# Kernel optimization log

Measured on AMD Instinct MI355X. Metric: run time of the kernel, lower is better.

Reference implementation:

```python
"""Hybrid bidirectional encoder trunk (DEPTH layers) with parallel head groups.

Each layer: h = RMSNorm_pre(x); one combined input projection of h is partitioned into
  [pool input u | pool gate zp | q | k | v | attention gate za];
  head group A: multi-scale centred pooling mixer (4 channel groups, windows 2/4/8/16,
    cumulative-sum means minus the token, per-group linear map, per-channel scale), gated by silu(zp);
  head group B: bidirectional differential attention (4 heads, two softmax maps per head,
    rotary positions, learned lambda, per-head RMSNorm, (1 - lambda_init) scaling), gated by silu(za);
  the two group outputs are concatenated and mapped by one output projection;
  x = x + RMSNorm_post(out).
The same parameter arrays process two request groups:
  x_prompt (BATCH, SEQ, D_MODEL) -> y_prompt (BATCH, SEQ, D_MODEL)
  x_sample (DEC_BATCH, DEC_SEQ, D_MODEL) -> y_sample (DEC_BATCH, DEC_SEQ, D_MODEL)
"""
import math
import jax, jax.numpy as jnp
from jax import lax

D_MODEL = 1024
BATCH = 2
SEQ = 16384
DEPTH = 2
DEC_BATCH = 8
DEC_SEQ = 4096

MIX_WIDTH = D_MODEL
POOL_WIDTH = MIX_WIDTH // 2
ATTN_WIDTH = MIX_WIDTH - POOL_WIDTH
POOL_WINDOWS = (2, 4, 8, 16)
N_POOL_GROUPS = len(POOL_WINDOWS)
POOL_GROUP_DIM = POOL_WIDTH // N_POOL_GROUPS
DIFF_HEAD_DIM = 64
N_HEADS = ATTN_WIDTH // (2 * DIFF_HEAD_DIM)
V_HEAD_DIM = 2 * DIFF_HEAD_DIM
ROPE_THETA = 10000.0
Q_BLOCK = 128
NORM_EPS = 1e-6
SUBLN_EPS = 1e-5
IN_WIDTH = 2 * POOL_WIDTH + 4 * ATTN_WIDTH
SPLIT_POINTS = (POOL_WIDTH, 2 * POOL_WIDTH, 2 * POOL_WIDTH + ATTN_WIDTH,
                2 * POOL_WIDTH + 2 * ATTN_WIDTH, 2 * POOL_WIDTH + 3 * ATTN_WIDTH)


def rms_norm(x, g, eps=NORM_EPS):
    xf = x.astype(jnp.float32)
    y = xf * lax.rsqrt(jnp.mean(xf * xf, axis=-1, keepdims=True) + eps)
    return (y * g.astype(jnp.float32)).astype(x.dtype)


def rope(x, S):
    dh = x.shape[-1]
    pos = jnp.arange(S, dtype=jnp.float32)
    inv_freq = ROPE_THETA ** (-jnp.arange(0, dh, 2, dtype=jnp.float32) / dh)
    ang = pos[:, None] * inv_freq[None, :]
    cos = jnp.concatenate([jnp.cos(ang), jnp.cos(ang)], -1)[None, :, None, None, :].astype(x.dtype)
    sin = jnp.concatenate([jnp.sin(ang), jnp.sin(ang)], -1)[None, :, None, None, :].astype(x.dtype)
    x1, x2 = jnp.split(x, 2, axis=-1)
    return x * cos + jnp.concatenate([-x2, x1], axis=-1) * sin


def multiscale_pool(u, pool_w, pool_scale):
    B, S, _ = u.shape
    uf = u.astype(jnp.float32).reshape(B, S, N_POOL_GROUPS, POOL_GROUP_DIM)
    cs = jnp.concatenate([jnp.zeros((B, 1, N_POOL_GROUPS, POOL_GROUP_DIM), jnp.float32),
                          jnp.cumsum(uf, axis=1)], axis=1)
    t = jnp.arange(S)
    means = []
    for g, w in enumerate(POOL_WINDOWS):
        lo = jnp.clip(t - w // 2, 0, S)
        hi = jnp.clip(t - w // 2 + w, 0, S)
        csg = cs[:, :, g]
        s = jnp.take(csg, hi, axis=1) - jnp.take(csg, lo, axis=1)
        means.append(s / (hi - lo).astype(jnp.float32)[None, :, None])
    diff = (jnp.stack(means, axis=2) - uf).astype(u.dtype)
    out = jnp.einsum('bsgc,gcd->bsgd', diff, pool_w).reshape(B, S, POOL_WIDTH)
    return out * pool_scale


def diff_attention(q, k, v, lam, subln_g, lambda_init):
    B, S, H, _, dh = q.shape
    nblk = S // Q_BLOCK
    qb = q.reshape(B, nblk, Q_BLOCK, H, 2, dh).transpose(1, 0, 2, 3, 4, 5)
    scale = dh ** -0.5

    def block(qblk):
        s = jnp.einsum('bqhcd,bkhcd->bhcqk', qblk, k,
                       preferred_element_type=jnp.float32) * scale
        p = jax.nn.softmax(s, axis=-1)
        a = p[:, :, 0] - lam * p[:, :, 1]
        return jnp.einsum('bhqk,bkhe->bqhe', a.astype(v.dtype), v)

    o = lax.map(block, qb)
    o = o.transpose(1, 0, 2, 3, 4).reshape(B, S, H, V_HEAD_DIM)
    o = rms_norm(o, subln_g, SUBLN_EPS) * (1.0 - lambda_init)
    return o.reshape(B, S, ATTN_WIDTH)


def layer(x, l, pre_g, w_in, pool_w, pool_scale, lq1, lk1, lq2, lk2, subln_g, w_out, post_g):
    B, S, _ = x.shape
    h = rms_norm(x, pre_g)
    proj = h @ w_in
    u, zp, q, k, v, za = jnp.split(proj, SPLIT_POINTS, axis=-1)
    pool_out = multiscale_pool(u, pool_w, pool_scale) * jax.nn.silu(zp)
    q = rope(q.reshape(B, S, N_HEADS, 2, DIFF_HEAD_DIM), S)
    k = rope(k.reshape(B, S, N_HEADS, 2, DIFF_HEAD_DIM), S)
    v = v.reshape(B, S, N_HEADS, V_HEAD_DIM)
    lambda_init = 0.8 - 0.6 * math.exp(-0.3 * l)
    lam = (jnp.exp(jnp.sum(lq1.astype(jnp.float32) * lk1.astype(jnp.float32)))
           - jnp.exp(jnp.sum(lq2.astype(jnp.float32) * lk2.astype(jnp.float32)))
           + lambda_init)
    attn_out = diff_attention(q, k, v, lam, subln_g, lambda_init) * jax.nn.silu(za)
    y = jnp.concatenate([pool_out, attn_out], axis=-1) @ w_out
    return x + rms_norm(y, post_g)


def trunk(x, pre_norm_g, w_in, pool_w, pool_scale, lambda_q1, lambda_k1,
          lambda_q2, lambda_k2, subln_g, w_out, post_norm_g):
    for l in range(DEPTH):
        x = layer(x, l, pre_norm_g[l], w_in[l], pool_w[l], pool_scale[l],
                  lambda_q1[l], lambda_k1[l], lambda_q2[l], lambda_k2[l],
                  subln_g[l], w_out[l], post_norm_g[l])
    return x


def setup_inputs(seed: int = 0) -> dict:
    key = jax.random.key(seed)
    ks = jax.random.split(key, 14)
    f32 = jnp.float32
    return {
        "x_prompt": jax.random.normal(ks[0], (BATCH, SEQ, D_MODEL), f32),
        "x_sample": jax.random.normal(ks[1], (DEC_BATCH, DEC_SEQ, D_MODEL), f32),
        "pre_norm_g": 1.0 + 0.02 * jax.random.normal(ks[2], (DEPTH, D_MODEL), f32),
        "w_in": jax.random.normal(ks[3], (DEPTH, D_MODEL, IN_WIDTH), f32) * D_MODEL ** -0.5,
        "pool_w": jax.random.normal(ks[4], (DEPTH, N_POOL_GROUPS, POOL_GROUP_DIM, POOL_GROUP_DIM), f32) * POOL_GROUP_DIM ** -0.5,
        "pool_scale": 1.0 + 0.02 * jax.random.normal(ks[5], (DEPTH, POOL_WIDTH), f32),
        "lambda_q1": 0.1 * jax.random.normal(ks[6], (DEPTH, DIFF_HEAD_DIM), f32),
        "lambda_k1": 0.1 * jax.random.normal(ks[7], (DEPTH, DIFF_HEAD_DIM), f32),
        "lambda_q2": 0.1 * jax.random.normal(ks[8], (DEPTH, DIFF_HEAD_DIM), f32),
        "lambda_k2": 0.1 * jax.random.normal(ks[9], (DEPTH, DIFF_HEAD_DIM), f32),
        "subln_g": 1.0 + 0.02 * jax.random.normal(ks[10], (DEPTH, V_HEAD_DIM), f32),
        "w_out": jax.random.normal(ks[11], (DEPTH, MIX_WIDTH, D_MODEL), f32) * MIX_WIDTH ** -0.5,
        "post_norm_g": 1.0 + 0.02 * jax.random.normal(ks[12], (DEPTH, D_MODEL), f32),
    }


def reference(x_prompt, x_sample, pre_norm_g, w_in, pool_w, pool_scale, lambda_q1, lambda_k1,
              lambda_q2, lambda_k2, subln_g, w_out, post_norm_g):
    y_prompt = trunk(x_prompt, pre_norm_g, w_in, pool_w, pool_scale, lambda_q1, lambda_k1,
                     lambda_q2, lambda_k2, subln_g, w_out, post_norm_g)
    y_sample = trunk(x_sample, pre_norm_g, w_in, pool_w, pool_scale, lambda_q1, lambda_k1,
                     lambda_q2, lambda_k2, subln_g, w_out, post_norm_g)
    return (y_prompt, y_sample)
```

## Files before the change

kernel.hip:

```cpp
#include <hip/hip_runtime.h>
#include <hip/hip_cooperative_groups.h>
#include <cstdio>
#include <cstdint>
namespace cg = cooperative_groups;

#ifndef REP_ATT
#define REP_ATT 0
#endif
#ifndef STAGGER_MAP
#define STAGGER_MAP 1
#endif
#ifndef REP_POST
#define REP_POST 0
#endif
#ifndef REP_GEMM
#define REP_GEMM 0
#endif
#ifndef MK_MULTI
#define MK_MULTI 0
#endif

typedef unsigned short bf16_t;
using bf16x8 = __attribute__((ext_vector_type(8))) short;
using s16x4  = __attribute__((ext_vector_type(4))) short;
// ... 24 lines not shown
__device__ __forceinline__ float bf2f(unsigned short b) { return __uint_as_float(((unsigned)b) << 16); }
__device__ __forceinline__ float bflo(unsigned w) { return __uint_as_float(w << 16); }
__device__ __forceinline__ float bfhi(unsigned w) { return __uint_as_float(w & 0xffff0000u); }
__device__ __forceinline__ bf16_t f2bf(float f) { return (bf16_t)(cvtpk(f, 0.f) & 0xffffu); }
__host__ __device__ __forceinline__ int perm32(int rho) { const int n = rho >> 4, i = rho & 15; return 8 * (i >> 2) + 4 * n + (i & 3); }
__device__ __forceinline__ float silu(float z) { return z * __builtin_amdgcn_rcpf(1.f + __builtin_amdgcn_exp2f(-1.4426950408889634f * z)); }
__device__ __forceinline__ int opaque_tid() { int t = threadIdx.x; asm volatile("" : "+v"(t)); return t; }
__device__ __forceinline__ float wave_sum(float v) {
#pragma unroll
  for (int o = 32; o >= 1; o >>= 1) v += __shfl_xor(v, o);
  return v;
}

__device__ __forceinline__ int src_col_in(int s) {
  const int type = s >> 9, within = s & 511;
  if (type == 0) return 512 + within;
  if (type == 1) return 2560 + within;
  if (type == 5) return 2048 + within;
  const int p = within & 63, wcl = p >> 5, fq = (p >> 3) & 3, n = (p >> 2) & 1, jj = p & 3;
  const int d = wcl * 16 + fq * 4 + jj + 32 * n;
  return (type == 3 ? 1024 : 1536) + (within & ~63) + d;
}

__device__ void phase0(const Params& p, char* shm) {
  const int tid = opaque_tid(), nth = blockDim.x;
  float* tile = (float*)shm;
  float* Wt = tile + 64 * 65 + 32;
  float* Pw = Wt + 64 * 128;
  constexpr int NT_U = DEPTH * 8 * 16, NT_IN = DEPTH * 40 * 16, NT_OUT = DEPTH * 16 * 16;
  for (int it = blockIdx.x; it < NT_U + NT_IN + NT_OUT; it += gridDim.x) {
    __syncthreads();
    if (it < NT_U + NT_IN) {
      int l, n0, k0; const bool isu = it < NT_U;
      if (isu) { l = it / 128; const int r = it % 128; n0 = C_U + (r / 16) * 64; k0 = (r % 16) * 64; }
      else { const int i2 = it - NT_U; l = i2 / 640; const int r = i2 % 640; int nt = r / 16; if (nt >= 16) nt += 8; n0 = nt * 64; k0 = (r % 16) * 64; }
      const float* W = p.w_in + (size_t)l * DM * NPROJ; const float* g = p.pre_g + l * DM;
      if (isu) {
        const int gi = (n0 - C_U) >> 7, d0 = (n0 - C_U) & 127;
        for (int e = tid; e < 64 * 128; e += nth) { const int c = e & 127, kk = e >> 7; Wt[e] = W[(size_t)(k0 + kk) * NPROJ + gi * 128 + c]; }
        for (int e = tid; e < 128 * 64; e += nth) { const int d = e & 63, c = e >> 6; Pw[e] = p.pool_w[((size_t)(l * 4 + gi) * 128 + c) * 128 + d0 + d]; }
        __syncthreads();
        for (int e = tid; e < 4096; e += nth) {
          const int nn = e & 63, kk = e >> 6, nrow = n0 + nn; const int s = (nrow & ~31) + perm32(nrow & 31), dl = s - n0;
          float a = 0.f;
#pragma unroll 8
          for (int c = 0; c < 128; ++c) a = fmaf(Wt[kk * 128 + c], Pw[c * 64 + dl], a);
          tile[kk * 65 + nn] = a * g[k0 + kk];
        }
      } else {
        for (int e = tid; e < 4096; e += nth) {
          const int nn = e & 63, kk = e >> 6, k = k0 + kk, nrow = n0 + nn;
          const int s = (nrow & ~31) + perm32(nrow & 31);
          tile[kk * 65 + nn] = W[(size_t)k * NPROJ + src_col_in(s)] * g[k];
        }
      }
      __syncthreads();
      bf16_t* O = p.WinT + (size_t)l * NPROJ * DM;
      for (int e = tid; e < 4096; e += nth) { const int kk = e & 63, nn = e >> 6; O[(size_t)(n0 + nn) * DM + k0 + kk] = f2bf(tile[kk * 65 + nn]); }
    } else {
      const int it2 = it - NT_U - NT_IN, l = it2 / 256, r = it2 % 256, n0 = (r / 16) * 64, k0 = (r % 16) * 64;
      const float* W = p.w_out + (size_t)l * DM * DM;
      for (int e = tid; e < 4096; e += nth) {
        const int nn = e & 63, kk = e >> 6, nrow = n0 + nn; const int s = (nrow & ~31) + perm32(nrow & 31);
        tile[kk * 65 + nn] = W[(size_t)(k0 + kk) * DM + s];
      }
      __syncthreads();
      bf16_t* O = p.WoutT + (size_t)l * DM * DM;
      for (int e = tid; e < 4096; e += nth) { const int kk = e & 63, nn = e >> 6; O[(size_t)(n0 + nn) * DM + k0 + kk] = f2bf(tile[kk * 65 + nn]); }
    }
  }
  if (blockIdx.x == 0) {
    for (int i = tid; i < XCD_BAR_WORDS; i += nth) p.bar[i] = 0u;
    if (tid < DEPTH * 160) p.kmax2[tid] = 0.f;
    if (tid < 32) { const double c = exp(-(double)tid * (9.210340371976184 / 32.0)) * 0.15915494309189535; const float h = (float)c; p.rope[2 * tid] = h; p.rope[2 * tid + 1] = (float)(c - (double)h); }
    if (tid >= 64 && tid < 64 + 64 * DEPTH) {
      const int l = (tid >> 6) - 1, i = tid & 63;
      float a = p.lq1[l * 64 + i] * p.lk1[l * 64 + i], b = p.lq2[l * 64 + i] * p.lk2[l * 64 + i];
      a = wave_sum(a); b = wave_sum(b);
      const float li = 0.8f - 0.6f * expf(-0.3f * (float)l);
      if (i == 0) p.lam[l] = expf(a) - expf(b) + li;
    }
  }
  const int wid = tid >> 6, lane = tid & 63, nw = nth >> 6;
  for (int row = blockIdx.x * nw + wid; row < T_TOK; row += gridDim.x * nw) {
    const float* xr = row < TP ? p.xp + (size_t)row * DM : p.xs + (size_t)(row - TP) * DM;
    bf16_t* xo = (bf16_t*)p.out + (size_t)row * LDX;
    float ss = 0.f;
#pragma unroll
    for (int i = 0; i < 4; ++i) {
      const f32x4 v = *(const f32x4*)(xr + i * 256 + lane * 4);
      ss += v[0] * v[0] + v[1] * v[1] + v[2] * v[2] + v[3] * v[3];
      u32x2 w = {cvtpk(v[0], v[1]), cvtpk(v[2], v[3])};
      *(u32x2*)(xo + i * 256 + lane * 4) = w;
    }
    ss = wave_sum(ss);
    if (lane == 0) p.rinv[row] = __builtin_amdgcn_rsqf(ss * (1.f / DM) + 1e-6f);
  }
}

namespace gm {
constexpr int BM = 256, BK = 64, HALF = 128, NXCD = 8, WGM = 8, HT = HALF * BK;
__device__ __forceinline__ int lds_byte(int r, int c) { int st = (r >> 4) * 2 + (c >> 5), rr = r & 15, cc = c & 31, ob = rr * 64 + cc * 2; return st * 1024 + (ob ^ (((ob >> 9) & 1) << 5)); }
__device__ __forceinline__ void stage_rc(int b, int& R, int& C) { int st = b / 1024, sb = b % 1024, swz = sb ^ (((sb >> 9) & 1) << 5); R = (st >> 1) * 16 + swz / 64; C = (st & 1) * 32 + (swz % 64) / 2; }

#define LAS __attribute__((address_space(3)))
template <class Epi>
__device__ __forceinline__ void gemm_phase(const bf16_t* __restrict__ A, const int lda, const bf16_t* __restrict__ Bt, const int N, const Epi& E, char* shmc) {
  constexpr int K = 1024, nt = K / BK, HTB = HALF * BK * 2;
  LAS unsigned char* lds = (LAS unsigned char*)shmc;
  const int tid = opaque_tid(), wid = __builtin_amdgcn_readfirstlane(tid >> 6), lane = tid & 63, wr = wid >> 2, wc = wid & 3, fr = lane & 15, fq = lane >> 4;
  unsigned voffA[2], voffB[2];
#pragma unroll
  for (int i = 0; i < 2; ++i) { int R, C; stage_rc(tid * 16 + i * 8192, R, C); voffA[i] = (unsigned)(R * lda + C) * 2u; voffB[i] = (unsigned)(R * K + C) * 2u; }
  const size_t kstep = (size_t)(BK * 2);
  const size_t hstepA = (size_t)HALF * lda * 2, hstepB = (size_t)HALF * K * 2;
  const size_t tstepA = 2 * hstepA, tstepB = 2 * hstepB;
  const unsigned ldsw = (unsigned)wid * 1024u;
  const int aoff = lds_byte(wr * 64 + fr, fq * 8), boff = lds_byte(wc * 32 + fr, fq * 8);
#define PG8_SA(b, h) (((b) * 2 + (h)) * HTB)
#define PG8_SB(b, h) ((4 + (b) * 2 + (h)) * HTB)
#define PG8_STAGE(bufoff, gbase, voff) do { _Pragma("unroll") for (int _i = 0; _i < 2; ++_i) \
        __builtin_amdgcn_global_load_lds((const unsigned*)((const char*)(gbase) + (voff)[_i]), (LAS unsigned*)(lds + (bufoff) + ldsw + _i * 8192), 16, 0, 0); } while (0)
#define PG8_LDA(dst, b, h) do { _Pragma("unroll") for (int m = 0; m < 4; ++m) _Pragma("unroll") for (int k = 0; k < 2; ++k) dst[m][k] = *(const LAS bf16x8*)(lds + PG8_SA(b, h) + aoff + m * 2048 + k * 1024); } while (0)
#define PG8_LDB(dst, b, h) do { _Pragma("unroll") for (int n = 0; n < 2; ++n) _Pragma("unroll") for (int k = 0; k < 2; ++k) dst[n][k] = *(const LAS bf16x8*)(lds + PG8_SB(b, h) + boff + n * 2048 + k * 1024); } while (0)
#define PG8_MMA(ai, bj, At, Bx) do { __builtin_amdgcn_s_setprio(1); _Pragma("unroll") for (int m = 0; m < 4; ++m) _Pragma("unroll") for (int n = 0; n < 2; ++n) _Pragma("unroll") for (int k = 0; k < 2; ++k) \
        acc[ai][bj][m][n] = __builtin_amdgcn_mfma_f32_16x16x32_bf16(Bx[n][k], At[m][k], acc[ai][bj][m][n], 0, 0, 0); __builtin_amdgcn_s_setprio(0); } while (0)
#define PG8_WAIT_V(n) asm volatile("s_waitcnt vmcnt(" #n ")" ::: "memory")
#define PG8_WAIT_L(n) asm volatile("s_waitcnt lgkmcnt(" #n ")" ::: "memory")
#define PG8_BAR __builtin_amdgcn_s_barrier()
#define PG8_SCHED __builtin_amdgcn_sched_barrier(0)
  const int nM = T_TOK / BM, nN = N / BM, nwg = nM * nN, G = gridDim.x, cblk = blockIdx.x;
  auto next_unit = [&](int i, int& pm, int& pn) -> bool {
    const long L = (long)i * G + cblk; if (L >= nwg) return false;
    int wgid = (int)L; { const int q = nwg / NXCD, r = nwg % NXCD, xcd = wgid % NXCD, off = wgid / NXCD; wgid = (xcd < r ? xcd * (q + 1) : r * (q + 1) + (xcd - r) * q) + off; }
    const int nig = WGM * nN, gid = wgid / nig, fm = gid * WGM, gsz = (nM - fm) < WGM ? (nM - fm) : WGM;
    pm = fm + ((wgid % nig) % gsz); pn = (wgid % nig) / gsz; return true;
  };
  int cpm, cpn, npm = 0, npn = 0, ui = 0;
  if (!next_unit(0, cpm, cpn)) return;
  f32x4 acc[2][2][4][2];
#pragma unroll
  for (int a = 0; a < 2; ++a)
#pragma unroll
    for (int b = 0; b < 2; ++b)
#pragma unroll
      for (int m = 0; m < 4; ++m)
#pragma unroll
        for (int n = 0; n < 2; ++n) acc[a][b][m][n] = (f32x4){0.f, 0.f, 0.f, 0.f};
  bf16x8 At[4][2], B0[2][2], B1[2][2];
  const char* cA = (const char*)A + (size_t)cpm * tstepA; const char* cB = (const char*)Bt + (size_t)cpn * tstepB;
  PG8_STAGE(PG8_SB(0, 0), cB, voffB); PG8_STAGE(PG8_SB(0, 1), cB + hstepB, voffB); PG8_STAGE(PG8_SA(0, 0), cA, voffA); PG8_STAGE(PG8_SA(0, 1), cA + hstepA, voffA);
  if (wr == 1) PG8_BAR;
  PG8_WAIT_V(2); PG8_BAR;
  PG8_STAGE(PG8_SB(1, 0), cB + kstep, voffB); PG8_STAGE(PG8_SA(1, 0), cA + kstep, voffA); PG8_STAGE(PG8_SB(1, 1), cB + hstepB + kstep, voffB);
  PG8_WAIT_V(6); PG8_BAR;
  for (;;) {
    const bool has_next = next_unit(ui + 1, npm, npn);
    const char* nA = has_next ? (const char*)A + (size_t)npm * tstepA : cA; const char* nB = has_next ? (const char*)Bt + (size_t)npn * tstepB : cB;
    for (int t = 0; t < nt; t += 2) {
      const bool last = (t == nt - 2);
      const char* a1 = cA + (size_t)(t + 1) * kstep;
      const char* a2 = last ? nA : cA + (size_t)(t + 2) * kstep; const char* b2 = last ? nB : cB + (size_t)(t + 2) * kstep;
      const char* a3 = a2 + kstep; const char* b3 = b2 + kstep;
      PG8_LDB(B0, 0, 0); PG8_LDB(B1, 0, 1); PG8_SCHED; PG8_LDA(At, 0, 0); PG8_STAGE(PG8_SA(1, 1), a1 + hstepA, voffA);
      PG8_WAIT_V(8); PG8_WAIT_L(0); PG8_BAR; PG8_MMA(0, 0, At, B0); PG8_MMA(0, 1, At, B1); PG8_BAR; PG8_SCHED;
      PG8_LDA(At, 0, 1); PG8_STAGE(PG8_SB(0, 0), b2, voffB); PG8_STAGE(PG8_SB(0, 1), b2 + hstepB, voffB); PG8_STAGE(PG8_SA(0, 0), a2, voffA);
      PG8_WAIT_V(8); PG8_WAIT_L(0); PG8_BAR; PG8_MMA(1, 0, At, B0); PG8_MMA(1, 1, At, B1); PG8_BAR; PG8_SCHED;
      PG8_LDB(B0, 1, 0); PG8_LDB(B1, 1, 1); PG8_SCHED; PG8_LDA(At, 1, 0); PG8_STAGE(PG8_SA(0, 1), a2 + hstepA, voffA);
      PG8_WAIT_V(8); PG8_WAIT_L(0); PG8_BAR; PG8_MMA(0, 0, At, B0); PG8_MMA(0, 1, At, B1); PG8_BAR; PG8_SCHED;
      PG8_LDA(At, 1, 1); PG8_STAGE(PG8_SB(1, 0), b3, voffB); PG8_STAGE(PG8_SB(1, 1), b3 + hstepB, voffB); PG8_STAGE(PG8_SA(1, 0), a3, voffA);
      PG8_WAIT_V(8); PG8_WAIT_L(0); PG8_BAR; PG8_MMA(1, 0, At, B0); PG8_MMA(1, 1, At, B1); PG8_BAR; PG8_SCHED;
    }
    if (wr == 0) PG8_BAR;
    E(acc, cpm, cpn, wr, wc, fr, fq);
    if (!has_next) break;
#pragma unroll
    for (int a = 0; a < 2; ++a)
#pragma unroll
      for (int b = 0; b < 2; ++b)
#pragma unroll
        for (int m = 0; m < 4; ++m)
#pragma unroll
          for (int n = 0; n < 2; ++n) acc[a][b][m][n] = (f32x4){0.f, 0.f, 0.f, 0.f};
    cpm = npm; cpn = npn; cA = nA; cB = nB; ++ui;
    if (wr == 1) PG8_BAR;
  }
  PG8_WAIT_V(0);
  PG8_BAR;
#undef PG8_SA
#undef PG8_SB
#undef PG8_STAGE
#undef PG8_LDA
#undef PG8_LDB
#undef PG8_MMA
}

struct EpiIn {
  const float* rinv; const float* rope; bf16_t* proj; float* kmax2;
  __device__ __forceinline__ void operator()(const f32x4 (&acc)[2][2][4][2], int pm, int pn, int wr, int wc, int fr, int fq) const {
    const bool isrope = (pn >= 6 && pn <= 9); const float qs = (pn == 6 || pn == 7) ? QSCALE : 1.f;
    const bool isk = (pn == 8 || pn == 9);
    float kmx[2] = {0.f, 0.f};
    float ch[4], cl[4];
    if (isrope) {
#pragma unroll
      for (int jj = 0; jj < 4; ++jj) { const int i = (wc & 1) * 16 + fq * 4 + jj; ch[jj] = rope[2 * i]; cl[jj] = rope[2 * i + 1]; }
    }
#pragma unroll
    for (int ai = 0; ai < 2; ++ai)
#pragma unroll
      for (int m = 0; m < 4; ++m) {
        const int row = pm * BM + ai * HALF + wr * 64 + m * 16 + fr;
        const float ri = rinv[row];
        float cs[4], sn[4];
        if (isrope) {
          const float pos = (float)(row < TP ? (row & (S_P - 1)) : (row & (S_S - 1)));
#pragma unroll
          for (int jj = 0; jj < 4; ++jj) {
            const float h = pos * ch[jj], e = fmaf(pos, ch[jj], -h) + pos * cl[jj];
            const float rev = (h - floorf(h)) + e;
            sn[jj] = __builtin_amdgcn_sinf(rev); cs[jj] = __builtin_amdgcn_cosf(rev);
          }
        }
        bf16_t* rowp = proj + (size_t)row * NPROJ + pn * BM + wc * 32 + 8 * fq;
#pragma unroll
        for (int bj = 0; bj < 2; ++bj) {
          f32x4 v0 = acc[ai][bj][m][0] * ri, v1 = acc[ai][bj][m][1] * ri;
          if (isrope) {
#pragma unroll
            for (int jj = 0; jj < 4; ++jj) { const float a = v0[jj], b = v1[jj]; v0[jj] = (a * cs[jj] - b * sn[jj]) * qs; v1[jj] = (b * cs[jj] + a * sn[jj]) * qs; }
          }
          u32x4 w; w.x = cvtpk(v0[0], v0[1]); w.y = cvtpk(v0[2], v0[3]); w.z = cvtpk(v1[0], v1[1]); w.w = cvtpk(v1[2], v1[3]);
          *(u32x4*)(rowp + bj * HALF) = w;
          if (isk) { float ss = v0[0] * v0[0] + v0[1] * v0[1] + v0[2] * v0[2] + v0[3] * v0[3] + v1[0] * v1[0] + v1[1] * v1[1] + v1[2] * v1[2] + v1[3] * v1[3];
            ss += __shfl_xor(ss, 16); ss += __shfl_xor(ss, 32); kmx[bj] = fmaxf(kmx[bj], ss); }
        }
      }
    if (isk) {
      const int row0 = pm * BM, sq = row0 < TP ? (row0 >> 14) : 2 + ((row0 - TP) >> 12);
#pragma unroll
      for (int bj = 0; bj < 2; ++bj) { float v = kmx[bj];
        v = fmaxf(v, __shfl_xor(v, 1)); v = fmaxf(v, __shfl_xor(v, 2)); v = fmaxf(v, __shfl_xor(v, 4)); v = fmaxf(v, __shfl_xor(v, 8));
        if ((fr | fq) == 0) atomicMax((unsigned*)(kmax2 + (sq * 4 + (pn - 8) * 2 + bj) * 4 + wc), __float_as_uint(v)); }
    }
  }
};
struct EpiOut {
  bf16_t* proj;
  __device__ __forceinline__ void operator()(const f32x4 (&acc)[2][2][4][2], int pm, int pn, int wr, int wc, int fr, int fq) const {
#pragma unroll
    for (int ai = 0; ai < 2; ++ai)
#pragma unroll
      for (int m = 0; m < 4; ++m) {
        const int row = pm * BM + ai * HALF + wr * 64 + m * 16 + fr;
        float* rowp = (float*)(proj + (size_t)row * NPROJ + C_U) + pn * BM + wc * 32 + 8 * fq;
#pragma unroll
        for (int bj = 0; bj < 2; ++bj) { *(f32x4*)(rowp + bj * HALF) = acc[ai][bj][m][0]; *(f32x4*)(rowp + bj * HALF + 4) = acc[ai][bj][m][1]; }
      }
  }
};
}

__device__ __forceinline__ void bf8_to_f(const u32x4 w, float* v) {
  v[0] = bflo(w.x); v[1] = bfhi(w.x); v[2] = bflo(w.y); v[3] = bfhi(w.y); v[4] = bflo(w.z); v[5] = bfhi(w.z); v[6] = bflo(w.w); v[7] = bfhi(w.w);
}
__device__ void pool_phase(const Params& p, int l, bool dry = false) {
  const int tid = opaque_tid(), c8 = tid & 63, tq = tid >> 6;
  const int g = c8 >> 4, hw = 1 << g;
  const float* sc = p.pool_scale + l * 512 + c8 * 8;
  float scl[8];
#pragma unroll
  for (int e = 0; e < 8; ++e) scl[e] = sc[e];
  for (int ch = blockIdx.x; ch < T_TOK / 128; ch += gridDim.x) {
    const int t0 = ch * 128 + tq * 16;
    const int S = t0 < TP ? S_P : S_S, pos0 = t0 & (S - 1), s0 = t0 - pos0;
    const bf16_t* ub = p.proj + (size_t)s0 * NPROJ + C_U + c8 * 8;
    float sum[8] = {0, 0, 0, 0, 0, 0, 0, 0};
#pragma unroll
    for (int j = 0; j < 16; ++j) {
      const int r = pos0 - hw + j; const bool ok = (j < 2 * hw) && r >= 0 && r < S; const int rc = min(max(r, 0), S - 1);
      float v[8]; bf8_to_f(*(const u32x4*)(ub + (size_t)rc * NPROJ), v); const float m = ok ? 1.f : 0.f;
#pragma unroll
      for (int e = 0; e < 8; ++e) sum[e] = fmaf(m, v[e], sum[e]);
    }
#pragma unroll
    for (int i4 = 0; i4 < 16; i4 += 4) {
      u32x4 wu[4], wz[4], wa[4], wsb[4];
#pragma unroll
      for (int q = 0; q < 4; ++q) {
        const int pos = pos0 + i4 + q, ra = pos + hw, rs = pos - hw;
        wu[q] = *(const u32x4*)(ub + (size_t)pos * NPROJ);
        wz[q] = *(const u32x4*)(p.proj + (size_t)(t0 + i4 + q) * NPROJ + C_ZP + c8 * 8);
        wa[q] = *(const u32x4*)(ub + (size_t)min(ra, S - 1) * NPROJ); wsb[q] = *(const u32x4*)(ub + (size_t)max(rs, 0) * NPROJ);
      }
#pragma unroll
      for (int q = 0; q < 4; ++q) {
        const int pos = pos0 + i4 + q, t = t0 + i4 + q;
        const int lo = max(pos - hw, 0), hi = min(pos + hw, S);
        const float inv = 1.f / (float)(hi - lo);
        float uc[8], z[8], va[8], vs[8], o[8];
        bf8_to_f(wu[q], uc); bf8_to_f(wz[q], z);
#pragma unroll
        for (int e = 0; e < 8; ++e) o[e] = (sum[e] * inv - uc[e]) * scl[e] * silu(z[e]);
        const u32x4 w = {cvtpk(o[0], o[1]), cvtpk(o[2], o[3]), cvtpk(o[4], o[5]), cvtpk(o[6], o[7])};
        if (!dry) *(u32x4*)(p.proj + (size_t)t * NPROJ + C_ZP + c8 * 8) = w;
        const int ra = pos + hw, rs = pos - hw; const float ma = ra < S ? 1.f : 0.f, ms = rs >= 0 ? 1.f : 0.f;
        bf8_to_f(wa[q], va); bf8_to_f(wsb[q], vs);
#pragma unroll
        for (int e = 0; e < 8; ++e) sum[e] = fmaf(ma, va[e], fmaf(-ms, vs[e], sum[e]));
      }
    }
  }
}

namespace at {
constexpr int KVBLK = 64, LDK = NPROJ;
constexpr size_t SHM_V = KVBLK * 128 * 2, SHM_K = KVBLK * 128 * 2;
constexpr float THRL = 11.5f;
#define KSWZ(row, colB) ((row) * 256 + ((colB) ^ (((row) & 7) << 4)))
__device__ __forceinline__ int crow(int r, int hi) { return (r & 3) + 8 * (r >> 2) + 4 * hi; }
template <bool SH> __device__ __forceinline__ void partialSM(f32x16& p0, f32x16& p1, float& m_reg, float& mn, float& alpha) {
  if constexpr (!SH) {
    alpha = 1.f;
#pragma unroll
    for (int r = 0; r < 16; ++r) { p0[r] = __builtin_amdgcn_exp2f(p0[r]); p1[r] = __builtin_amdgcn_exp2f(p1[r]); }
    return;
  }
  float pmax = p0[0];
#pragma unroll
  for (int r = 1; r < 16; ++r) pmax = fmaxf(pmax, p0[r]);
#pragma unroll
  for (int r = 0; r < 16; ++r) pmax = fmaxf(pmax, p1[r]);
  { auto rr = __builtin_amdgcn_permlane32_swap(__float_as_uint(pmax), __float_as_uint(pmax), false, false);
    pmax = fmaxf(__uint_as_float(rr[0]), __uint_as_float(rr[1])); }
  if (__builtin_expect(__all(pmax - m_reg <= THRL), 1)) { mn = m_reg; alpha = 1.f; }
  else { mn = fmaxf(m_reg, pmax); alpha = __builtin_amdgcn_exp2f(m_reg - mn); m_reg = mn; }
#pragma unroll
  for (int r = 0; r < 16; ++r) p0[r] = p0[r] - mn;
#pragma unroll
  for (int r = 0; r < 16; ++r) p1[r] = p1[r] - mn;
// ... 107 lines not shown
  }
#undef BLK_X
#undef BLK_Y
  if (hi == 0) li_l[r32] = l_reg; asm volatile("s_waitcnt lgkmcnt(0)" ::: "memory");
  float rli[16];
#pragma unroll
  for (int r = 0; r < 16; ++r) rli[r] = __builtin_amdgcn_rcpf(li_l[crow(r, hi)]);
  __syncthreads();
  float* X = (float*)lds;
  if (mp == 1) {
#pragma unroll
    for (int d = 0; d < 4; ++d)
#pragma unroll
      for (int r = 0; r < 16; ++r) X[(wq * 64 + d * 16 + r) * 64 + lane] = o[d][r] * rli[r] * lam;
  }
  __syncthreads();
  if (mp == 0) {
#pragma unroll
    for (int d = 0; d < 4; ++d)
#pragma unroll
      for (int r = 0; r < 16; ++r) { const int ix = (wq * 64 + d * 16 + r) * 64 + lane; X[ix] = o[d][r] * rli[r] - X[ix]; }
  }
  __syncthreads();
  {
    const int row = tid >> 2, dq = tid & 3, rl = row & 31, w = row >> 5, hh = (rl >> 2) & 1, r = (rl & 3) + 4 * (rl >> 3);
    const float* xb = X + (w * 64 + dq * 16 + r) * 64 + hh * 32;
    f32x4 a[8]; float ss = 0.f;
#pragma unroll
    for (int i = 0; i < 8; ++i) { a[i] = *(const f32x4*)(xb + i * 4); ss += a[i][0] * a[i][0] + a[i][1] * a[i][1] + a[i][2] * a[i][2] + a[i][3] * a[i][3]; }
    ss += __shfl_xor(ss, 1); ss += __shfl_xor(ss, 2);
    const float rn = __builtin_amdgcn_rsqf(ss * (1.f / 128.f) + 1e-5f) * oscale;
    bf16_t* zp = proj + (size_t)(tok0 + row) * NPROJ + C_ZA + h * 128 + dq * 32;
    const float* gg = subg + dq * 32;
#pragma unroll
    for (int i = 0; i < 4; ++i) {
      const u32x4 z = *(const u32x4*)(zp + i * 8);
      const f32x4 a0 = a[2 * i], a1 = a[2 * i + 1]; const f32x4 g0 = *(const f32x4*)(gg + i * 8), g1 = *(const f32x4*)(gg + i * 8 + 4);
      u32x4 wv;
      wv.x = cvtpk(a0[0] * rn * g0[0] * silu(bflo(z.x)), a0[1] * rn * g0[1] * silu(bfhi(z.x)));
      wv.y = cvtpk(a0[2] * rn * g0[2] * silu(bflo(z.y)), a0[3] * rn * g0[3] * silu(bfhi(z.y)));
      wv.z = cvtpk(a1[0] * rn * g1[0] * silu(bflo(z.z)), a1[1] * rn * g1[1] * silu(bfhi(z.z)));
      wv.w = cvtpk(a1[2] * rn * g1[2] * silu(bflo(z.w)), a1[3] * rn * g1[3] * silu(bfhi(z.w)));
      if (!dry) *(u32x4*)(zp + i * 8) = wv;
    }
  }
  __syncthreads();
#undef DMA
#undef GLDS16
#undef KBUF
#undef VBUF
#undef LANDED
#undef RESC
}

__device__ void attn_phase(const Params& p, int l, char* lds, bool dry = false) {
  const float lam = p.lam[l];
  const float oscale = 1.f - (0.8f - 0.6f * expf(-0.3f * (float)l));
  const float* subg = p.subln_g + l * 128;
  for (int u = blockIdx.x; u < 2048; u += gridDim.x) {
    int tok0, kv0, seq, h;
    if (u < 1024) { const int x = u & 7, j = u >> 3; const int b = x >> 2; h = x & 3; seq = S_P; kv0 = b * S_P; tok0 = kv0 + j * 128; }
    else { const int v = u - 1024, x = v & 7, j = v >> 3; const int pr = x * 4 + (j >> 5), b = pr >> 2; h = pr & 3; seq = S_S; kv0 = TP + b * S_S; tok0 = kv0 + (j & 31) * 128; }
    bool need;
    { const int tid = opaque_tid(), wid = tid >> 6, lane = tid & 63, r32 = lane & 31, hi = lane >> 5, wq = wid & 3, mp = wid >> 2;
      const int sq = tok0 < TP ? (tok0 >> 14) : 2 + ((tok0 - TP) >> 12);
      const float* km = p.kmax2 + ((l * 10 + sq) * 4 + h) * 4 + mp * 2;
      const float kmx = sqrtf(km[0] + km[1]) * 1.01f;
      const bf16_t* Qw = p.proj + (size_t)(tok0 + wq * 32 + r32) * NPROJ + C_Q + h * 128 + mp * 64 + hi * 8;
      float ss = 0.f;
#pragma unroll
      for (int d0 = 0; d0 < 4; ++d0) { const u32x4 w = *(const u32x4*)(Qw + d0 * 16);
        ss += bflo(w.x) * bflo(w.x) + bfhi(w.x) * bfhi(w.x) + bflo(w.y) * bflo(w.y) + bfhi(w.y) * bfhi(w.y) + bflo(w.z) * bflo(w.z) + bfhi(w.z) * bfhi(w.z) + bflo(w.w) * bflo(w.w) + bfhi(w.w) * bfhi(w.w); }
      ss += __shfl_xor(ss, 32);
      need = __any(!(sqrtf(ss) * kmx < 100.f)) != 0; }
    if (need) attn_unit<true>(p.proj, tok0, kv0, seq, h, lam, oscale, subg, lds, dry);
    else attn_unit<false>(p.proj, tok0, kv0, seq, h, lam, oscale, subg, lds, dry);
  }
}
}

__device__ void post_phase(const Params& p, int l) {
  const int tid = opaque_tid(), wid = tid >> 6, lane = tid & 63, nw = blockDim.x >> 6;
  const float* pg = p.post_g + l * DM;
  for (int row = blockIdx.x * nw + wid; row < T_TOK; row += gridDim.x * nw) {
    const float* yr = (const float*)(p.proj + (size_t)row * NPROJ + C_U);
    f32x4 y[4], x[4]; float ss = 0.f;
#pragma unroll
    for (int i = 0; i < 4; ++i) { y[i] = *(const f32x4*)(yr + i * 256 + lane * 4); ss += y[i][0] * y[i][0] + y[i][1] * y[i][1] + y[i][2] * y[i][2] + y[i][3] * y[i][3]; }
    bf16_t* xo = (bf16_t*)p.out + (size_t)row * LDX;
    if (l == 0) {
      const float* xr = row < TP ? p.xp + (size_t)row * DM : p.xs + (size_t)(row - TP) * DM;
#pragma unroll
      for (int i = 0; i < 4; ++i) x[i] = *(const f32x4*)(xr + i * 256 + lane * 4);
    } else {
#pragma unroll
      for (int i = 0; i < 4; ++i) {
        const u32x2 h = *(const u32x2*)(xo + i * 256 + lane * 4), lo = *(const u32x2*)(xo + DM + i * 256 + lane * 4);
        x[i][0] = bflo(h.x) + bflo(lo.x); x[i][1] = bfhi(h.x) + bfhi(lo.x); x[i][2] = bflo(h.y) + bflo(lo.y); x[i][3] = bfhi(h.y) + bfhi(lo.y);
      }
    }
    ss = wave_sum(ss);
    const float ry = __builtin_amdgcn_rsqf(ss * (1.f / DM) + 1e-6f);
    float s2 = 0.f;
#pragma unroll
    for (int i = 0; i < 4; ++i) {
      const f32x4 g = *(const f32x4*)(pg + i * 256 + lane * 4);
#pragma unroll
      for (int e = 0; e < 4; ++e) { x[i][e] = x[i][e] + y[i][e] * ry * g[e]; s2 += x[i][e] * x[i][e]; }
    }
    if (l == DEPTH - 1) {
      float* orow = p.out + (size_t)row * DM;
#pragma unroll
      for (int i = 0; i < 4; ++i) *(f32x4*)(orow + i * 256 + lane * 4) = x[i];
    } else {
      s2 = wave_sum(s2);
      if (lane == 0) p.rinv[row] = __builtin_amdgcn_rsqf(s2 * (1.f / DM) + 1e-6f);
#pragma unroll
      for (int i = 0; i < 4; ++i) {
        const unsigned h0 = cvtpk(x[i][0], x[i][1]), h1 = cvtpk(x[i][2], x[i][3]);
        const unsigned l0 = cvtpk(x[i][0] - bflo(h0), x[i][1] - bfhi(h0)), l1 = cvtpk(x[i][2] - bflo(h1), x[i][3] - bfhi(h1));
        *(u32x2*)(xo + i * 256 + lane * 4) = (u32x2){h0, h1}; *(u32x2*)(xo + DM + i * 256 + lane * 4) = (u32x2){l0, l1};
      }
    }
  }
}


#define XB_TMO      128
#define XB_XCNT(j)  (256  + 64 * (j))
#define XB_XSUB(j)  (1280 + 64 * (j))
#define XB_XGEN(j)  (2304 + 64 * (j))
#define XB_TOP      3328
#define XB_TOPGEN   3392
#define XB_SPIN_CAP (1u << 22)
#define XLAS __attribute__((address_space(3)))
__device__ __forceinline__ unsigned xb_ld(unsigned* p)              { return __hip_atomic_load(p, __ATOMIC_RELAXED, __HIP_MEMORY_SCOPE_AGENT); }
__device__ __forceinline__ unsigned xb_add(unsigned* p, unsigned v) { return __hip_atomic_fetch_add(p, v, __ATOMIC_RELAXED, __HIP_MEMORY_SCOPE_AGENT); }
__device__ __forceinline__ unsigned xb_xcc_id() { return (unsigned)__builtin_amdgcn_s_getreg((3 << 11) | 20) & 0xFu; }
#define XB_SPIN(cond, bar) do { unsigned _sp = 0; while (cond) { __builtin_amdgcn_s_sleep(1); \
    if ((++_sp & 255u) == 0u) { if (xb_ld(&(bar)[XB_TMO])) break; if (_sp > XB_SPIN_CAP) { atomicAdd(&(bar)[XB_TMO], 1u); break; } } } } while (0)
struct XcdBarrier { unsigned* bar; unsigned x; volatile XLAS unsigned* st; };
__device__ __forceinline__ XcdBarrier xcd_barrier_post(unsigned* bar, volatile XLAS unsigned* st) {
  XcdBarrier b; b.bar = bar; b.x = xb_xcc_id(); b.st = st;
  if (threadIdx.x == 0) (void)xb_add(&bar[XB_XCNT(b.x)], 1u);
  return b;
}
__device__ __forceinline__ void xcd_barrier_complete(unsigned* bar, unsigned x, unsigned& nloc, unsigned& nx) {
  const unsigned G = gridDim.x * gridDim.y * gridDim.z;
  unsigned sum, cnt, mine, sp = 0u;
  for (;;) {
    sum = 0u; cnt = 0u; mine = 0u;
#pragma unroll
    for (unsigned j = 0; j < 16; ++j) { const unsigned c = xb_ld(&bar[XB_XCNT(j)]); sum += c; cnt += (c > 0u) ? 1u : 0u; mine = (j == x) ? c : mine; }
    if (sum == G) break;
    __builtin_amdgcn_s_sleep(1);
    if ((++sp & 255u) == 0u) { if (xb_ld(&bar[XB_TMO])) break; if (sp > XB_SPIN_CAP) { atomicAdd(&bar[XB_TMO], 1u); break; } }
  }
  nloc = mine > 0u ? mine : 1u; nx = cnt > 0u ? cnt : 1u;
}
__device__ __forceinline__ void xcd_barrier(const XcdBarrier& b) {
  asm volatile("s_waitcnt vmcnt(0)" ::: "memory");
  __syncthreads();
  if (threadIdx.x == 0) {
    unsigned* bar = b.bar;
    __builtin_amdgcn_s_waitcnt(0);
    unsigned nloc = b.st[0], nx = b.st[1];
    if (nloc == 0u) { xcd_barrier_complete(bar, b.x, nloc, nx); b.st[0] = nloc; b.st[1] = nx; }
    const unsigned old = xb_add(&bar[XB_XSUB(b.x)], 1u);
    const unsigned gen = old / nloc;
    if (old + 1u == (gen + 1u) * nloc) {
      __builtin_amdgcn_fence(__ATOMIC_RELEASE, "agent");
      asm volatile("s_waitcnt vmcnt(0)" ::: "memory");
      const unsigned og = xb_add(&bar[XB_TOP], 1u);
      const unsigned tg = og / nx;
      if (og + 1u == (tg + 1u) * nx) xb_add(&bar[XB_TOPGEN], 1u);
      else XB_SPIN(xb_ld(&bar[XB_TOPGEN]) == tg, bar);
      __builtin_amdgcn_fence(__ATOMIC_ACQUIRE, "agent");
      xb_add(&bar[XB_XGEN(b.x)], 1u);
      asm volatile("s_waitcnt vmcnt(0)" ::: "memory");
    } else {
      XB_SPIN(xb_ld(&bar[XB_XGEN(b.x)]) == gen, bar);
      __builtin_amdgcn_fence(__ATOMIC_ACQUIRE, "agent");
      asm volatile("s_waitcnt vmcnt(0)" ::: "memory");
    }
  }
  __syncthreads();
}

__device__ __forceinline__ void run_phase(const Params& p, int ph, char* shm) {
  if (ph == 0) { phase0(p, shm); return; }
  const int l = (ph - 1) >> 2, s = (ph - 1) & 3;
  if (s == 0) { gm::EpiIn e{p.rinv, p.rope, p.proj, p.kmax2 + l * 160}; gm::gemm_phase(( const bf16_t*)p.out, LDX, p.WinT + (size_t)l * NPROJ * DM, NPROJ, e, shm); }
  else if (s == 1) { pool_phase(p, l); at::attn_phase(p, l, shm); }
  else if (s == 2) { gm::EpiOut e{p.proj}; gm::gemm_phase(p.proj, NPROJ, p.WoutT + (size_t)l * DM * DM, DM, e, shm); }
  else post_phase(p, l);
}

#if MK_MULTI
template <int S> __global__ void __launch_bounds__(NT_THREADS, 1) k_phase(Params p, int l) {
  extern __shared__ __attribute__((aligned(16))) char shm[];
  if (S == 0) phase0(p, shm); else run_phase(p, 1 + 4 * l + (S - 1), shm);
}
#else
__global__ void __launch_bounds__(NT_THREADS, 1) k_mega(Params p) {
  extern __shared__ __attribute__((aligned(16))) char shm[];
  cg::grid_group grid = cg::this_grid();
  volatile XLAS unsigned* xst = (volatile XLAS unsigned*)(XLAS char*)(shm + 131072 + 3072);
  if (threadIdx.x == 0) { xst[0] = 0u; xst[1] = 0u; xst[2] = 0u; xst[3] = 0u; }
  phase0(p, shm);
// ... 80 lines not shown
```

Baseline: 6.385 ms.

## Store output projection in bf16 and batch two rows per wave in prep/post

The output-projection epilogue now writes bf16 instead of fp32 into the projection scratch, and post_phase reads it back as bf16. This halves the store and reload traffic for the intermediate. The prep and post row loops also handle two rows per wave, issuing all loads before any compute to raise memory-level parallelism. In exchange, the pre-norm projection output loses precision before RMSNorm, and register use rises.

After: 6.224 ms. 2.5% less time.

```diff
diff --git a/kernel.hip b/kernel.hip
--- a/kernel.hip
+++ b/kernel.hip
@@ -130,19 +130,29 @@
     }
   }
   const int wid = tid >> 6, lane = tid & 63, nw = nth >> 6;
-  for (int row = blockIdx.x * nw + wid; row < T_TOK; row += gridDim.x * nw) {
-    const float* xr = row < TP ? p.xp + (size_t)row * DM : p.xs + (size_t)(row - TP) * DM;
-    bf16_t* xo = (bf16_t*)p.out + (size_t)row * LDX;
-    float ss = 0.f;
-#pragma unroll
-    for (int i = 0; i < 4; ++i) {
-      const f32x4 v = *(const f32x4*)(xr + i * 256 + lane * 4);
-      ss += v[0] * v[0] + v[1] * v[1] + v[2] * v[2] + v[3] * v[3];
-      u32x2 w = {cvtpk(v[0], v[1]), cvtpk(v[2], v[3])};
-      *(u32x2*)(xo + i * 256 + lane * 4) = w;
-    }
-    ss = wave_sum(ss);
-    if (lane == 0) p.rinv[row] = __builtin_amdgcn_rsqf(ss * (1.f / DM) + 1e-6f);
+  for (int row0 = (blockIdx.x * nw + wid) * 2; row0 < T_TOK; row0 += gridDim.x * nw * 2) {
+    f32x4 v[2][4];
+#pragma unroll
+    for (int q = 0; q < 2; ++q) {
+      const int row = row0 + q;
+      const float* xr = row < TP ? p.xp + (size_t)row * DM : p.xs + (size_t)(row - TP) * DM;
+#pragma unroll
+      for (int i = 0; i < 4; ++i) v[q][i] = *(const f32x4*)(xr + i * 256 + lane * 4);
+    }
+#pragma unroll
+    for (int q = 0; q < 2; ++q) {
+      const int row = row0 + q;
+      bf16_t* xo = (bf16_t*)p.out + (size_t)row * LDX;
+      float ss = 0.f;
+#pragma unroll
+      for (int i = 0; i < 4; ++i) {
+        ss += v[q][i][0] * v[q][i][0] + v[q][i][1] * v[q][i][1] + v[q][i][2] * v[q][i][2] + v[q][i][3] * v[q][i][3];
+        u32x2 w = {cvtpk(v[q][i][0], v[q][i][1]), cvtpk(v[q][i][2], v[q][i][3])};
+        *(u32x2*)(xo + i * 256 + lane * 4) = w;
+      }
+      ss = wave_sum(ss);
+      if (lane == 0) p.rinv[row] = __builtin_amdgcn_rsqf(ss * (1.f / DM) + 1e-6f);
+    }
   }
 }
 
@@ -301,9 +311,11 @@
 #pragma unroll
       for (int m = 0; m < 4; ++m) {
         const int row = pm * BM + ai * HALF + wr * 64 + m * 16 + fr;
-        float* rowp = (float*)(proj + (size_t)row * NPROJ + C_U) + pn * BM + wc * 32 + 8 * fq;
-#pragma unroll
-        for (int bj = 0; bj < 2; ++bj) { *(f32x4*)(rowp + bj * HALF) = acc[ai][bj][m][0]; *(f32x4*)(rowp + bj * HALF + 4) = acc[ai][bj][m][1]; }
+        bf16_t* rowp = proj + (size_t)row * NPROJ + C_U + pn * BM + wc * 32 + 8 * fq;
+#pragma unroll
+        for (int bj = 0; bj < 2; ++bj) { const f32x4 v0 = acc[ai][bj][m][0], v1 = acc[ai][bj][m][1];
+          u32x4 w; w.x = cvtpk(v0[0], v0[1]); w.y = cvtpk(v0[2], v0[3]); w.z = cvtpk(v1[0], v1[1]); w.w = cvtpk(v1[2], v1[3]);
+          *(u32x4*)(rowp + bj * HALF) = w; }
       }
   }
 };
@@ -577,49 +589,66 @@
 __device__ void post_phase(const Params& p, int l) {
   const int tid = opaque_tid(), wid = tid >> 6, lane = tid & 63, nw = blockDim.x >> 6;
   const float* pg = p.post_g + l * DM;
-  for (int row = blockIdx.x * nw + wid; row < T_TOK; row += gridDim.x * nw) {
-    const float* yr = (const float*)(p.proj + (size_t)row * NPROJ + C_U);
-    f32x4 y[4], x[4]; float ss = 0.f;
-#pragma unroll
-    for (int i = 0; i < 4; ++i) { y[i] = *(const f32x4*)(yr + i * 256 + lane * 4); ss += y[i][0] * y[i][0] + y[i][1] * y[i][1] + y[i][2] * y[i][2] + y[i][3] * y[i][3]; }
-    bf16_t* xo = (bf16_t*)p.out + (size_t)row * LDX;
-    if (l == 0) {
-      const float* xr = row < TP ? p.xp + (size_t)row * DM : p.xs + (size_t)(row - TP) * DM;
-#pragma unroll
-      for (int i = 0; i < 4; ++i) x[i] = *(const f32x4*)(xr + i * 256 + lane * 4);
-    } else {
+  constexpr int R = 2;
+  for (int row0 = (blockIdx.x * nw + wid) * R; row0 < T_TOK; row0 += gridDim.x * nw * R) {
+    f32x4 y[R][4], x[R][4]; u32x2 xh[R][4], xl[R][4], yb[R][4];
+#pragma unroll
+    for (int q = 0; q < R; ++q) {
+      const int row = row0 + q;
+      const bf16_t* yr = p.proj + (size_t)row * NPROJ + C_U;
+#pragma unroll
+      for (int i = 0; i < 4; ++i) yb[q][i] = *(const u32x2*)(yr + i * 256 + lane * 4);
+      if (l == 0) {
+        const float* xr = row < TP ? p.xp + (size_t)row * DM : p.xs + (size_t)(row - TP) * DM;
+#pragma unroll
+        for (int i = 0; i < 4; ++i) x[q][i] = *(const f32x4*)(xr + i * 256 + lane * 4);
+      } else {
+        const bf16_t* xo = (const bf16_t*)p.out + (size_t)row * LDX;
+#pragma unroll
+        for (int i = 0; i < 4; ++i) { xh[q][i] = *(const u32x2*)(xo + i * 256 + lane * 4); xl[q][i] = *(const u32x2*)(xo + DM + i * 256 + lane * 4); }
+      }
+    }
+#pragma unroll
+    for (int q = 0; q < R; ++q) {
+      const int row = row0 + q;
+      bf16_t* xo = (bf16_t*)p.out + (size_t)row * LDX;
+      float ss = 0.f;
+#pragma unroll
+      for (int i = 0; i < 4; ++i) { y[q][i] = (f32x4){bflo(yb[q][i].x), bfhi(yb[q][i].x), bflo(yb[q][i].y), bfhi(yb[q][i].y)};
+        ss += y[q][i][0] * y[q][i][0] + y[q][i][1] * y[q][i][1] + y[q][i][2] * y[q][i][2] + y[q][i][3] * y[q][i][3]; }
+      if (l != 0) {
+#pragma unroll
+        for (int i = 0; i < 4; ++i) {
+          const u32x2 h = xh[q][i], lo = xl[q][i];
+          x[q][i][0] = bflo(h.x) + bflo(lo.x); x[q][i][1] = bfhi(h.x) + bfhi(lo.x); x[q][i][2] = bflo(h.y) + bflo(lo.y); x[q][i][3] = bfhi(h.y) + bfhi(lo.y);
+        }
+      }
+      ss = wave_sum(ss);
+      const float ry = __builtin_amdgcn_rsqf(ss * (1.f / DM) + 1e-6f);
+      float s2 = 0.f;
 #pragma unroll
       for (int i = 0; i < 4; ++i) {
-        const u32x2 h = *(const u32x2*)(xo + i * 256 + lane * 4), lo = *(const u32x2*)(xo + DM + i * 256 + lane * 4);
-        x[i][0] = bflo(h.x) + bflo(lo.x); x[i][1] = bfhi(h.x) + bfhi(lo.x); x[i][2] = bflo(h.y) + bflo(lo.y); x[i][3] = bfhi(h.y) + bfhi(lo.y);
-      }
-    }
-    ss = wave_sum(ss);
-    const float ry = __builtin_amdgcn_rsqf(ss * (1.f / DM) + 1e-6f);
-    float s2 = 0.f;
-#pragma unroll
-    for (int i = 0; i < 4; ++i) {
-      const f32x4 g = *(const f32x4*)(pg + i * 256 + lane * 4);
-#pragma unroll
-      for (int e = 0; e < 4; ++e) { x[i][e] = x[i][e] + y[i][e] * ry * g[e]; s2 += x[i][e] * x[i][e]; }
-    }
-    if (l == DEPTH - 1) {
-      float* orow = p.out + (size_t)row * DM;
-#pragma unroll
-      for (int i = 0; i < 4; ++i) *(f32x4*)(orow + i * 256 + lane * 4) = x[i];
-    } else {
-      s2 = wave_sum(s2);
-      if (lane == 0) p.rinv[row] = __builtin_amdgcn_rsqf(s2 * (1.f / DM) + 1e-6f);
-#pragma unroll
-      for (int i = 0; i < 4; ++i) {
-        const unsigned h0 = cvtpk(x[i][0], x[i][1]), h1 = cvtpk(x[i][2], x[i][3]);
-        const unsigned l0 = cvtpk(x[i][0] - bflo(h0), x[i][1] - bfhi(h0)), l1 = cvtpk(x[i][2] - bflo(h1), x[i][3] - bfhi(h1));
-        *(u32x2*)(xo + i * 256 + lane * 4) = (u32x2){h0, h1}; *(u32x2*)(xo + DM + i * 256 + lane * 4) = (u32x2){l0, l1};
-      }
-    }
-  }
-}
-
+        const f32x4 g = *(const f32x4*)(pg + i * 256 + lane * 4);
+#pragma unroll
+        for (int e = 0; e < 4; ++e) { x[q][i][e] = x[q][i][e] + y[q][i][e] * ry * g[e]; s2 += x[q][i][e] * x[q][i][e]; }
+      }
+      if (l == DEPTH - 1) {
+        float* orow = p.out + (size_t)row * DM;
+#pragma unroll
+        for (int i = 0; i < 4; ++i) *(f32x4*)(orow + i * 256 + lane * 4) = x[q][i];
+      } else {
+        s2 = wave_sum(s2);
+        if (lane == 0) p.rinv[row] = __builtin_amdgcn_rsqf(s2 * (1.f / DM) + 1e-6f);
+#pragma unroll
+        for (int i = 0; i < 4; ++i) {
+          const unsigned h0 = cvtpk(x[q][i][0], x[q][i][1]), h1 = cvtpk(x[q][i][2], x[q][i][3]);
+          const unsigned l0 = cvtpk(x[q][i][0] - bflo(h0), x[q][i][1] - bfhi(h0)), l1 = cvtpk(x[q][i][2] - bflo(h1), x[q][i][3] - bfhi(h1));
+          *(u32x2*)(xo + i * 256 + lane * 4) = (u32x2){h0, h1}; *(u32x2*)(xo + DM + i * 256 + lane * 4) = (u32x2){l0, l1};
+        }
+      }
+    }
+  }
+}
 
 #define XB_TMO      128
 #define XB_XCNT(j)  (256  + 64 * (j))
```
